# Optimization experiments

Hardware: AMD Instinct MI355X
Metric: run time of the kernel (lower is better)

The kernel has to match this reference:

```python
"""One inference step (DEPTH layers) of a hybrid chunk-causal streaming encoder.

Each layer is a single pre-RMSNorm mixer sub-layer with three parallel branches
fed by ONE combined input projection of the normalised input:
  A: chunk-band softmax attention (8 heads x 64, QK-norm, clipped relative-position
     bias per head); frame t reads its own chunk and the previous 8 chunks.
  B: gated linear attention (GLA, 4 heads, key dim 64, value dim 128, low-rank
     rank-16 forget gate, tau=16), per-token causal recurrence evaluated in
     blocks of 16 frames carried by lax.scan; per-head RMS output norm.
  M: cross-attention (4 heads x 64, QK-norm) into 256 memory tokens.
Every branch output is multiplied by a SiLU gate path from the same projection,
lifted to D_MODEL by its own up-projection, the three are merged with per-channel
sigmoid gates (also from the combined projection), then one output projection
and a residual add.

Inputs:
  x_prompt    (BATCH, SEQ, D_MODEL)        first SEQ frames of BATCH new streams
  x_sample    (DEC_BATCH, DEC_SEQ, D_MODEL) next frames of DEC_BATCH running streams
  mem_prompt  (BATCH, 256, D_MODEL)        memory tokens of the prompt group
  cache_a_k, cache_a_v (DEPTH, DEC_BATCH, min(512, PAST_LEN), 8, 64)  chunk-band K/V rows
  state_gla   (DEPTH, DEC_BATCH, 4, 64, 128) GLA recurrent state
  cache_mem_k, cache_mem_v (DEPTH, DEC_BATCH, 256, 4, 64)  memory keys / values
  + weights (leading DEPTH axis).
Output tuple:
  (y_prompt (BATCH, SEQ, D_MODEL),
   y_sample (DEC_BATCH, DEC_SEQ, D_MODEL),
   new_a_k_prompt, new_a_v_prompt (DEPTH, BATCH, min(512, SEQ), 8, 64),
   new_gla_prompt (DEPTH, BATCH, 4, 64, 128),
   new_mem_k_prompt, new_mem_v_prompt (DEPTH, BATCH, 256, 4, 64),
   new_a_k_sample, new_a_v_sample (DEPTH, DEC_BATCH, DEC_SEQ, 8, 64),
   new_gla_sample (DEPTH, DEC_BATCH, 4, 64, 128))
"""
import jax, jax.numpy as jnp
from jax import lax
import numpy as np

D_MODEL = 1024
BATCH = 2
SEQ = 8192
DEPTH = 1
DEC_BATCH = 32
DEC_SEQ = 16
PAST_LEN = 1024

CHUNK = 64
LEFT_CHUNKS = 8
HEAD_DIM = 64
H_A = 8
W_A = H_A * HEAD_DIM
REL_CLIP = 128
H_B = 4
DK_B = 64
DV_B = 128
W_BK = H_B * DK_B
W_BV = H_B * DV_B
GATE_RANK = 16
GATE_TAU = 16.0
GLA_BLOCK = 16
N_MEM = 256
H_M = 4
W_M = H_M * HEAD_DIM
EPS = 1e-6
IN_SIZES = (W_A, W_A, W_A, W_A, W_BK, W_BK, W_BV, GATE_RANK, W_BV, W_M, W_M, D_MODEL, D_MODEL, D_MODEL)
D_IN = sum(IN_SIZES)


def rms_norm(x, g):
    xf = x.astype(jnp.float32)
    y = xf * lax.rsqrt(jnp.mean(xf * xf, axis=-1, keepdims=True) + EPS)
    return (y * g.astype(jnp.float32)).astype(x.dtype)


def split_heads(z, n):
    return z.reshape(*z.shape[:-1], n, z.shape[-1] // n)


def rel_bias_lookup(table, dist):
    return table[:, jnp.clip(dist, -REL_CLIP, REL_CLIP) + REL_CLIP].astype(jnp.float32)


def band_attention_prompt(q, k, v, table):
    b, t, h, hd = q.shape
    nc = t // CHUNK
    band = (LEFT_CHUNKS + 1) * CHUNK
    qc = q.reshape(b, nc, CHUNK, h, hd)
    pad = ((0, 0), (LEFT_CHUNKS * CHUNK, 0), (0, 0), (0, 0))
    idx = jnp.arange(nc)[:, None] + jnp.arange(LEFT_CHUNKS + 1)[None, :]
    kc = jnp.pad(k, pad).reshape(b, nc + LEFT_CHUNKS, CHUNK, h, hd)[:, idx].reshape(b, nc, band, h, hd)
    vc = jnp.pad(v, pad).reshape(b, nc + LEFT_CHUNKS, CHUNK, h, hd)[:, idx].reshape(b, nc, band, h, hd)
    dist = (LEFT_CHUNKS * CHUNK + jnp.arange(CHUNK))[:, None] - jnp.arange(band)[None, :]
    bias = rel_bias_lookup(table, dist)
    valid = jnp.repeat(idx >= LEFT_CHUNKS, CHUNK, axis=1)
    s = jnp.einsum('bnqhd,bnkhd->bnhqk', qc, kc).astype(jnp.float32) * (hd ** -0.5) + bias[None, None]
    s = jnp.where(valid[None, :, None, None, :], s, -jnp.inf)
    p = jax.nn.softmax(s, axis=-1).astype(v.dtype)
    o = jnp.einsum('bnhqk,bnkhd->bnqhd', p, vc)
    return o.reshape(b, t, h * hd)


def band_attention_step(q, k_new, v_new, k_past, v_past, table):
    b, s_len, h, hd = q.shape
    L = k_past.shape[1]
    kk = jnp.concatenate([k_past, k_new], axis=1)
    vv = jnp.concatenate([v_past, v_new], axis=1)
    dist = (L + jnp.arange(s_len))[:, None] - jnp.arange(L + s_len)[None, :]
    bias = rel_bias_lookup(table, dist)
    s = jnp.einsum('bqhd,bkhd->bhqk', q, kk).astype(jnp.float32) * (hd ** -0.5) + bias[None]
    p = jax.nn.softmax(s, axis=-1).astype(vv.dtype)
    o = jnp.einsum('bhqk,bkhd->bqhd', p, vv)
    return o.reshape(b, s_len, h * hd)


def memory_attention(q, mk, mv):
    b, t, h, hd = q.shape
    s = jnp.einsum('bqhd,bmhd->bhqm', q, mk).astype(jnp.float32) * (hd ** -0.5)
    p = jax.nn.softmax(s, axis=-1).astype(mv.dtype)
    return jnp.einsum('bhqm,bmhd->bqhd', p, mv).reshape(b, t, h * hd)


def gla_scan(q, k, v, log_a, s0):
    b, t, h, _ = q.shape
    pad = (-t) % GLA_BLOCK

    def blocks(z):
        z = jnp.pad(z.astype(jnp.float32), ((0, 0), (0, pad), (0, 0), (0, 0)))
        return z.reshape(b, -1, GLA_BLOCK, h, z.shape[-1]).transpose(1, 0, 3, 2, 4)

    causal = jnp.tril(jnp.ones((GLA_BLOCK, GLA_BLOCK), dtype=bool))

    def step(S, blk):
        qi, ki, vi, ai = blk
        cum = jnp.cumsum(ai, axis=-2)
        last = cum[..., -1:, :]
        diff = jnp.where(causal[:, :, None], cum[..., :, None, :] - cum[..., None, :, :], -jnp.inf)
        att = jnp.einsum('bhtd,bhsd,bhtsd->bhts', qi, ki, jnp.exp(diff))
        o = jnp.einsum('bhts,bhsv->bhtv', att, vi) + jnp.einsum('bhtd,bhdv->bhtv', qi * jnp.exp(cum), S)
        S = S * jnp.exp(last)[..., 0, :, None] + jnp.einsum('bhsd,bhsv->bhdv', ki * jnp.exp(last - cum), vi)
        return S, o

    S, o = lax.scan(step, s0.astype(jnp.float32), (blocks(q), blocks(k), blocks(v), blocks(log_a)))
    o = o.transpose(1, 0, 3, 2, 4).reshape(b, -1, h, v.shape[-1])[:, :t]
    return o.astype(v.dtype), S.astype(s0.dtype)


def memory_kv(mem, g_mem, w_mem_kv, g_km):
    mh = rms_norm(mem, g_mem)
    mk, mv = jnp.split(mh @ w_mem_kv, 2, axis=-1)
    return rms_norm(split_heads(mk, H_M), g_km), split_heads(mv, H_M)


def hybrid_layer(x, attend_a, mem_k, mem_v, s0, norm_in, w_in, g_qa, g_ka, rel_bias,
                 w_gate2, b_gate, g_gla_out, g_qm, w_up_a, w_up_b, w_up_m, w_out):
    b, t, _ = x.shape
    h = rms_norm(x, norm_in)
    proj = h @ w_in
    (qa, ka, va, za, qb, kb, vb, glr, zb, qm, zm, gate_a, gate_b, gate_m) = jnp.split(
        proj, np.cumsum(IN_SIZES)[:-1].tolist(), axis=-1)
    qa = rms_norm(split_heads(qa, H_A), g_qa)
    ka = rms_norm(split_heads(ka, H_A), g_ka)
    va = split_heads(va, H_A)
    out_a = attend_a(qa, ka, va, rel_bias)
    log_a = jax.nn.log_sigmoid((glr @ w_gate2 + b_gate).astype(jnp.float32)) / GATE_TAU
    o_b, s_new = gla_scan(split_heads(qb, H_B) * (DK_B ** -0.5), split_heads(kb, H_B),
                          split_heads(vb, H_B), split_heads(log_a, H_B), s0)
    out_b = rms_norm(o_b, g_gla_out).reshape(b, t, W_BV)
    out_m = memory_attention(rms_norm(split_heads(qm, H_M), g_qm), mem_k, mem_v)
    u = (jax.nn.sigmoid(gate_a) * ((out_a * jax.nn.silu(za)) @ w_up_a)
         + jax.nn.sigmoid(gate_b) * ((out_b * jax.nn.silu(zb)) @ w_up_b)
         + jax.nn.sigmoid(gate_m) * ((out_m * jax.nn.silu(zm)) @ w_up_m))
    return x + u @ w_out, ka, va, s_new


def setup_inputs(seed: int = 0) -> dict:
    key = jax.random.key(seed)
    ks = iter(jax.random.split(key, 32))

    def nrm(shape, scale):
        return jax.random.normal(next(ks), shape, jnp.float32) * scale

    a_keep = min(LEFT_CHUNKS * CHUNK, PAST_LEN)
    return {
        "x_prompt": nrm((BATCH, SEQ, D_MODEL), 1.0),
        "x_sample": nrm((DEC_BATCH, DEC_SEQ, D_MODEL), 1.0),
        "mem_prompt": nrm((BATCH, N_MEM, D_MODEL), 1.0),
        "cache_a_k": nrm((DEPTH, DEC_BATCH, a_keep, H_A, HEAD_DIM), 1.0),
        "cache_a_v": nrm((DEPTH, DEC_BATCH, a_keep, H_A, HEAD_DIM), 1.0),
        "state_gla": nrm((DEPTH, DEC_BATCH, H_B, DK_B, DV_B), 1.0),
        "cache_mem_k": nrm((DEPTH, DEC_BATCH, N_MEM, H_M, HEAD_DIM), 1.0),
        "cache_mem_v": nrm((DEPTH, DEC_BATCH, N_MEM, H_M, HEAD_DIM), 1.0),
        "norm_in": 1.0 + nrm((DEPTH, D_MODEL), 0.02),
        "w_in": nrm((DEPTH, D_MODEL, D_IN), D_MODEL ** -0.5),
        "g_qa": 1.0 + nrm((DEPTH, HEAD_DIM), 0.02),
        "g_ka": 1.0 + nrm((DEPTH, HEAD_DIM), 0.02),
        "rel_bias": nrm((DEPTH, H_A, 2 * REL_CLIP + 1), 0.5),
        "w_gate2": nrm((DEPTH, GATE_RANK, W_BK), GATE_RANK ** -0.5),
        "b_gate": nrm((DEPTH, W_BK), 0.1),
        "g_gla_out": 1.0 + nrm((DEPTH, DV_B), 0.02),
        "g_mem": 1.0 + nrm((DEPTH, D_MODEL), 0.02),
        "w_mem_kv": nrm((DEPTH, D_MODEL, 2 * W_M), D_MODEL ** -0.5),
        "g_qm": 1.0 + nrm((DEPTH, HEAD_DIM), 0.02),
        "g_km": 1.0 + nrm((DEPTH, HEAD_DIM), 0.02),
        "w_up_a": nrm((DEPTH, W_A, D_MODEL), W_A ** -0.5),
        "w_up_b": nrm((DEPTH, W_BV, D_MODEL), W_BV ** -0.5),
        "w_up_m": nrm((DEPTH, W_M, D_MODEL), W_M ** -0.5),
        "w_out": nrm((DEPTH, D_MODEL, D_MODEL), 0.5 * D_MODEL ** -0.5),
    }


def reference(x_prompt, x_sample, mem_prompt, cache_a_k, cache_a_v, state_gla, cache_mem_k,
              cache_mem_v, norm_in, w_in, g_qa, g_ka, rel_bias, w_gate2, b_gate, g_gla_out,
              g_mem, w_mem_kv, g_qm, g_km, w_up_a, w_up_b, w_up_m, w_out):
    xp, xs = x_prompt, x_sample
    keep_p = min(LEFT_CHUNKS * CHUNK, x_prompt.shape[1])
    akp, avp, sgp, mkp, mvp, aks, avs, sgs = [], [], [], [], [], [], [], []
    for l in range(DEPTH):
        weights = (norm_in[l], w_in[l], g_qa[l], g_ka[l], rel_bias[l], w_gate2[l], b_gate[l],
                   g_gla_out[l], g_qm[l], w_up_a[l], w_up_b[l], w_up_m[l], w_out[l])
        mk, mv = memory_kv(mem_prompt, g_mem[l], w_mem_kv[l], g_km[l])
        s0 = jnp.zeros((xp.shape[0], H_B, DK_B, DV_B), state_gla.dtype)
        xp, ka, va, sp = hybrid_layer(xp, band_attention_prompt, mk, mv, s0, *weights)
        akp.append(ka[:, -keep_p:])
        avp.append(va[:, -keep_p:])
        sgp.append(sp)
        mkp.append(mk)
        mvp.append(mv)
        past_k, past_v = cache_a_k[l], cache_a_v[l]
        attend_step = lambda q, k, v, tab: band_attention_step(q, k, v, past_k, past_v, tab)
        xs, ka_s, va_s, ss = hybrid_layer(xs, attend_step, cache_mem_k[l], cache_mem_v[l],
                                          state_gla[l], *weights)
        aks.append(ka_s)
        avs.append(va_s)
        sgs.append(ss)
    return (xp, xs, jnp.stack(akp), jnp.stack(avp), jnp.stack(sgp), jnp.stack(mkp), jnp.stack(mvp),
            jnp.stack(aks), jnp.stack(avs), jnp.stack(sgs))
```

## Files before the change

kernel.hip:

```cpp
#include <hip/hip_runtime.h>
#include <hip/hip_cooperative_groups.h>
#include <cstdio>
#include <cstdint>
namespace cg = cooperative_groups;

#define LAS __attribute__((address_space(3)))
#define DI __device__ __forceinline__
typedef unsigned short bf16_t;
typedef short bf16x8 __attribute__((ext_vector_type(8)));
typedef float f32x2 __attribute__((ext_vector_type(2)));
typedef float f32x4 __attribute__((ext_vector_type(4)));
typedef float f32x16 __attribute__((ext_vector_type(16)));
typedef unsigned u32x2 __attribute__((ext_vector_type(2)));
typedef unsigned u32x4 __attribute__((ext_vector_type(4)));
typedef __bf16 bf2v __attribute__((ext_vector_type(2)));

DI unsigned pk2(float a, float b) { f32x2 v = {a, b}; bf2v r = __builtin_convertvector(v, bf2v); return __builtin_bit_cast(unsigned, r); }
DI bf16_t f2bf(float a) { return (bf16_t)(pk2(a, 0.f) & 0xffffu); }
DI float bf2f(bf16_t v) { return __uint_as_float(((unsigned)v) << 16); }
DI float bflo(unsigned w) { return __uint_as_float(w << 16); }
DI float bfhi(unsigned w) { return __uint_as_float(w & 0xffff0000u); }
DI u32x4 pack8(f32x4 a, f32x4 b) { u32x4 w; w.x = pk2(a[0], a[1]); w.y = pk2(a[2], a[3]); w.z = pk2(b[0], b[1]); w.w = pk2(b[2], b[3]); return w; }
#define MFMA32(a, b, c) __builtin_amdgcn_mfma_f32_32x32x16_bf16((a), (b), (c), 0, 0, 0)
#define LDS_WAIT() asm volatile("s_waitcnt lgkmcnt(0)" ::: "memory")
// ... 329 lines not shown
                        }
                        *(u32x4*)(ub + 32 * bj) = pack8(v0, v1);
                    }
                }
            }
        }
    } else {
#pragma unroll
        for (int ai = 0; ai < 2; ++ai) {
            f32x4 xv[4][2][2];
#pragma unroll
            for (int m = 0; m < 4; ++m) {
                const int r = u.pm * 256 + rl0 + 128 * ai + 16 * m;
                const float* xr = (r < T_P ? p.x_prompt + (size_t)r * 1024 : p.x_sample + (size_t)(r - T_P) * 1024) + u.coff + cl0;
#pragma unroll
                for (int bj = 0; bj < 2; ++bj)
#pragma unroll
                    for (int n = 0; n < 2; ++n) xv[m][bj][n] = *(const f32x4*)(xr + 32 * bj + 4 * n);
            }
#pragma unroll
            for (int m = 0; m < 4; ++m) {
                const int r = u.pm * 256 + rl0 + 128 * ai + 16 * m;
                float* yr = p.out + O_Y + (size_t)r * 1024 + u.coff + cl0;
#pragma unroll
                for (int bj = 0; bj < 2; ++bj)
#pragma unroll
                    for (int n = 0; n < 2; ++n) *(f32x4*)(yr + 32 * bj + 4 * n) = acc[ai][bj][m][n] + xv[m][bj][n];
            }
        }
    }
}

template <int PH>
DI void gemm_phase(const Params& p, LAS unsigned char* lds, int mode) {
    int tid = threadIdx.x; asm volatile("" : "+v"(tid));
    const int wid = __builtin_amdgcn_readfirstlane(tid >> 6), lane = tid & 63, wr = wid >> 2, wc = wid & 3, fr = lane & 15, fq = lane >> 4;
    int rA[2], rB[2], c2[2];
#pragma unroll
    for (int i = 0; i < 2; ++i) { int R, C; stage_rc(tid * 16 + i * 8192, R, C); rA[i] = R; rB[i] = (R & ~31) + perm32(R & 31); c2[i] = C * 2; }
    const unsigned ldsw = (unsigned)wid * 1024u;
    const int aoff = lds_byte(wr * 64 + fr, fq * 8), boff = lds_byte(wc * 32 + fr, fq * 8);
#define G_SA(b, h) (((b) * 2 + (h)) * HTB)
#define G_SB(b, h) ((4 + (b) * 2 + (h)) * HTB)
#define G_STAGE(bufoff, gbase, rows, ldbv) do { _Pragma("unroll") for (int _i = 0; _i < 2; ++_i) \
        __builtin_amdgcn_global_load_lds((const unsigned*)((const char*)(gbase) + (unsigned)((rows)[_i] * (ldbv) + c2[_i])), (LAS unsigned*)(lds + (bufoff) + ldsw + _i * 8192), 16, 0, 0); } while (0)
#define G_LDA(dst, b, h) do { _Pragma("unroll") for (int m = 0; m < 4; ++m) _Pragma("unroll") for (int k = 0; k < 2; ++k) dst[m][k] = *(const LAS bf16x8*)(lds + G_SA(b, h) + aoff + m * 2048 + k * 1024); } while (0)
#define G_LDB(dst, b, h) do { _Pragma("unroll") for (int n = 0; n < 2; ++n) _Pragma("unroll") for (int k = 0; k < 2; ++k) dst[n][k] = *(const LAS bf16x8*)(lds + G_SB(b, h) + boff + n * 2048 + k * 1024); } while (0)
#define G_MMA(ai, bj, At, Bt) do { __builtin_amdgcn_s_setprio(1); _Pragma("unroll") for (int m = 0; m < 4; ++m) _Pragma("unroll") for (int n = 0; n < 2; ++n) _Pragma("unroll") for (int k = 0; k < 2; ++k) \
        acc[ai][bj][m][n] = __builtin_amdgcn_mfma_f32_16x16x32_bf16(Bt[n][k], At[m][k], acc[ai][bj][m][n], 0, 0, 0); __builtin_amdgcn_s_setprio(0); } while (0)
#define G_WAIT_V(n) asm volatile("s_waitcnt vmcnt(" #n ")" ::: "memory")
#define G_WAIT_L(n) asm volatile("s_waitcnt lgkmcnt(" #n ")" ::: "memory")
#define G_BAR __builtin_amdgcn_s_barrier()
#define G_SCHED __builtin_amdgcn_sched_barrier(0)
    Unit cur, nxt; int ui = 0;
    if (!get_unit<PH>(p, 0, cur, mode)) return;
    f32x4 acc[2][2][4][2];
#pragma unroll
    for (int a = 0; a < 2; ++a)
#pragma unroll
        for (int b = 0; b < 2; ++b)
#pragma unroll
            for (int m = 0; m < 4; ++m)
#pragma unroll
                for (int n = 0; n < 2; ++n) acc[a][b][m][n] = (f32x4){0.f, 0.f, 0.f, 0.f};
    bf16x8 At[4][2], B0[2][2], B1[2][2];
    const char* cA = cur.A; const char* cB = cur.B; int cl = cur.ldb; size_t ch = (size_t)128 * cl;
    if (GEMM_SP2) {
        G_STAGE(G_SB(0, 0), cB, rB, cl); G_STAGE(G_SB(0, 1), cB + ch, rB, cl); G_STAGE(G_SA(0, 0), cA, rA, cl); G_STAGE(G_SA(0, 1), cA + ch, rA, cl);
        if (wr == 1) G_BAR;
        G_WAIT_V(2); G_BAR;
        G_STAGE(G_SB(1, 0), cB + 128, rB, cl); G_STAGE(G_SA(1, 0), cA + 128, rA, cl); G_STAGE(G_SB(1, 1), cB + ch + 128, rB, cl);
        G_WAIT_V(6); G_BAR;
    } else {
        G_STAGE(G_SB(0, 0), cB, rB, cl); G_STAGE(G_SA(0, 0), cA, rA, cl); G_STAGE(G_SB(0, 1), cB + ch, rB, cl); G_STAGE(G_SA(0, 1), cA + ch, rA, cl);
        if (wr == 1) G_BAR;
        G_WAIT_V(4); G_BAR;
        G_STAGE(G_SB(1, 0), cB + 128, rB, cl); G_STAGE(G_SA(1, 0), cA + 128, rA, cl); G_STAGE(G_SB(1, 1), cB + ch + 128, rB, cl);
        G_WAIT_V(6); G_BAR;
    }
    for (;;) {
        const bool has_next = get_unit<PH>(p, ui + 1, nxt, mode);
        const char* nA = has_next ? nxt.A : cA; const char* nB = has_next ? nxt.B : cB; const int nl = has_next ? nxt.ldb : cl; const size_t nh = (size_t)128 * nl;
        const int nt = cur.nt;
        for (int t = 0; t < nt; t += 2) {
            const bool last = (t == nt - 2);
            const char* a1 = cA + (size_t)(t + 1) * 128;
            const char* a2 = last ? nA : cA + (size_t)(t + 2) * 128; const char* b2 = last ? nB : cB + (size_t)(t + 2) * 128;
            const int l2 = last ? nl : cl; const size_t h2 = last ? nh : ch;
            const char* a3 = a2 + 128; const char* b3 = b2 + 128;
            if (GEMM_SP2) {
                G_LDB(B0, 0, 0); G_LDB(B1, 0, 1); G_SCHED; G_LDA(At, 0, 0); G_STAGE(G_SA(1, 1), a1 + ch, rA, cl);
                G_WAIT_V(8); G_WAIT_L(0); G_BAR; G_MMA(0, 0, At, B0); G_MMA(0, 1, At, B1); G_BAR; G_SCHED;
                G_LDA(At, 0, 1); G_STAGE(G_SB(0, 0), b2, rB, l2); G_STAGE(G_SB(0, 1), b2 + h2, rB, l2); G_STAGE(G_SA(0, 0), a2, rA, l2);
                G_WAIT_V(8); G_WAIT_L(0); G_BAR; G_MMA(1, 0, At, B0); G_MMA(1, 1, At, B1); G_BAR; G_SCHED;
                G_LDB(B0, 1, 0); G_LDB(B1, 1, 1); G_SCHED; G_LDA(At, 1, 0); G_STAGE(G_SA(0, 1), a2 + h2, rA, l2);
                G_WAIT_V(8); G_WAIT_L(0); G_BAR; G_MMA(0, 0, At, B0); G_MMA(0, 1, At, B1); G_BAR; G_SCHED;
                G_LDA(At, 1, 1); G_STAGE(G_SB(1, 0), b3, rB, l2); G_STAGE(G_SB(1, 1), b3 + h2, rB, l2); G_STAGE(G_SA(1, 0), a3, rA, l2);
                G_WAIT_V(8); G_WAIT_L(0); G_BAR; G_MMA(1, 0, At, B0); G_MMA(1, 1, At, B1); G_BAR; G_SCHED;
            } else {
                G_LDB(B0, 0, 0); G_SCHED; G_LDA(At, 0, 0); G_STAGE(G_SA(1, 1), a1 + ch, rA, cl);
                G_WAIT_L(8); G_BAR; G_WAIT_L(0); G_MMA(0, 0, At, B0); G_BAR; G_SCHED;
                G_LDB(B1, 0, 1); G_STAGE(G_SB(0, 0), b2, rB, l2);
                G_BAR; G_WAIT_L(0); G_MMA(0, 1, At, B1); G_BAR;
                G_LDA(At, 0, 1); G_STAGE(G_SA(0, 0), a2, rA, l2);
                G_BAR; G_WAIT_L(0); G_MMA(1, 0, At, B0); G_BAR; G_SCHED;
                G_STAGE(G_SB(0, 1), b2 + h2, rB, l2);
                G_WAIT_V(6); G_BAR; G_MMA(1, 1, At, B1); G_BAR;
                G_LDB(B0, 1, 0); G_SCHED; G_LDA(At, 1, 0); G_STAGE(G_SA(0, 1), a2 + h2, rA, l2);
                G_WAIT_L(8); G_BAR; G_WAIT_L(0); G_MMA(0, 0, At, B0); G_BAR; G_SCHED;
                G_LDB(B1, 1, 1); G_STAGE(G_SB(1, 0), b3, rB, l2);
                G_BAR; G_WAIT_L(0); G_MMA(0, 1, At, B1); G_BAR;
                G_LDA(At, 1, 1); G_STAGE(G_SA(1, 0), a3, rA, l2);
                G_BAR; G_WAIT_L(0); G_MMA(1, 0, At, B0); G_BAR; G_SCHED;
                G_STAGE(G_SB(1, 1), b3 + h2, rB, l2);
                G_WAIT_V(6); G_BAR; G_MMA(1, 1, At, B1); G_BAR;
            }
        }
        if (GEMM_ALIGN) { if (wr == 0) G_BAR; }
        epilogue<PH>(p, acc, cur, wr, wc, fr, fq);
        if (!has_next) break;
#pragma unroll
        for (int a = 0; a < 2; ++a)
#pragma unroll
            for (int b = 0; b < 2; ++b)
#pragma unroll
                for (int m = 0; m < 4; ++m)
#pragma unroll
                    for (int n = 0; n < 2; ++n) acc[a][b][m][n] = (f32x4){0.f, 0.f, 0.f, 0.f};
        cur = nxt; cA = nA; cB = nB; cl = nl; ch = nh; ++ui;
        if (GEMM_ALIGN) { if (wr == 1) G_BAR; }
    }
    G_WAIT_V(0);
    if (!GEMM_ALIGN) { if (wr == 0) G_BAR; }
    G_BAR;
}

DI void transpose_item(const float* W, int ldw, bf16_t* WT, int ldt, LAS float* scr, int lane) {
    float tv[32];
#pragma unroll
    for (int i = 0; i < 32; ++i) tv[i] = W[(size_t)(2 * i + (lane >> 5)) * ldw + (lane & 31)];
#pragma unroll
    for (int i = 0; i < 32; ++i) scr[(2 * i + (lane >> 5)) * 33 + (lane & 31)] = tv[i];
    LDS_WAIT();
    const int c = lane & 7;
#pragma unroll
    for (int j = 0; j < 4; ++j) {
        const int n = (lane >> 3) + 8 * j; const LAS float* s = scr + (8 * c) * 33 + n;
        u32x4 o; o.x = pk2(s[0 * 33], s[1 * 33]); o.y = pk2(s[2 * 33], s[3 * 33]); o.z = pk2(s[4 * 33], s[5 * 33]); o.w = pk2(s[6 * 33], s[7 * 33]);
        *(u32x4*)(WT + (size_t)n * ldt + 8 * c) = o;
    }
    LDS_WAIT();
}

DI float wave_sum(float v) {
#pragma unroll
    for (int o = 1; o < 64; o <<= 1) v += __shfl_xor(v, o);
    return v;
}

DI void rows_job(const float* src, const float* g, bf16_t* dst, int nrows, int woff, int gw, int NGW, int lane) {
    int s0 = gw - woff; if (s0 < 0) s0 += NGW;
    for (int r0 = s0; r0 < nrows; r0 += 4 * NGW) {
        f32x4 v[4][4];
#pragma unroll
        for (int q = 0; q < 4; ++q) {
            const int r = r0 + q * NGW;
            if (r < nrows) {
#pragma unroll
                for (int j = 0; j < 4; ++j) v[q][j] = ((const f32x4*)(src + (size_t)r * 1024))[lane + 64 * j]; }
        }
#pragma unroll
        for (int q = 0; q < 4; ++q) {
            const int r = r0 + q * NGW;
            if (r < nrows) {
                float ssum = 0.f;
#pragma unroll
                for (int j = 0; j < 4; ++j) ssum += (v[q][j][0] * v[q][j][0] + v[q][j][1] * v[q][j][1]) + (v[q][j][2] * v[q][j][2] + v[q][j][3] * v[q][j][3]);
                const float rstd = rsqrtf(wave_sum(ssum) * (1.f / 1024.f) + EPS);
#pragma unroll
                for (int j = 0; j < 4; ++j) { const f32x4 gg = ((const f32x4*)g)[lane + 64 * j]; u32x2 w; w.x = pk2(v[q][j][0] * rstd * gg[0], v[q][j][1] * rstd * gg[1]); w.y = pk2(v[q][j][2] * rstd * gg[2], v[q][j][3] * rstd * gg[3]); ((u32x2*)(dst + (size_t)r * 1024))[lane + 64 * j] = w; }
            }
        }
    }
}

DI int lgrp(int g) { return 2 * (g & 3) + (g >> 2); }

DI void p0_prep(const Params& p, LAS unsigned char* lds) {
    int tid = threadIdx.x; asm volatile("" : "+v"(tid));
    const int lane = tid & 63, wid = __builtin_amdgcn_readfirstlane(tid >> 6);
    const int gw = blockIdx.x * 8 + wid, NGW = gridDim.x * 8;
    unsigned char* ws = p.ws;
    LAS float* scr = (LAS float*)(lds + wid * 8448);
    constexpr int J1 = 28 * 128, J2 = J1 + 256, J3 = J2 + 256, J4 = J3 + 256, J5 = J4 + 128, J6 = J5 + 512;
    for (int it = gw; it < J6; it += NGW) {
        if (it < J1) {
            int t = it >> 7; const int rem = it & 127, g = rem >> 4, kb = rem & 15; if (t >= 12) t += 1;
            const bool sw = (t == 4 || t == 5 || t == 10 || t == 11);
            const int src = (t < 12 ? 256 * t : 256 * (t - 1) + 16) + 32 * (sw ? g : lgrp(g));
            transpose_item(p.w_in + (size_t)(64 * kb) * 7184 + src, 7184, (bf16_t*)(ws + OFF_WINT) + (size_t)(t * 256 + 32 * g) * 1024 + 64 * kb, 1024, scr, lane);
        } else if (it < J2) {
            const int j = it - J1, t = j >> 7, rem = j & 127, g = rem >> 4, kb = rem & 15;
            const int src = 256 * t + 32 * (t ? g : lgrp(g));
            transpose_item(p.w_mem_kv + (size_t)(64 * kb) * 512 + src, 512, (bf16_t*)(ws + OFF_WMEM) + (size_t)(t * 256 + 32 * g) * 1024 + 64 * kb, 1024, scr, lane);
        } else if (it < J4) {
            const int j0 = it - J2, which = j0 >> 8, j = j0 & 255, t = j >> 6, rem = j & 63, g = rem >> 3, kb = rem & 7;
            const float* W = which ? p.w_up_b : p.w_up_a;
            transpose_item(W + (size_t)(64 * kb) * 1024 + 256 * t + 32 * lgrp(g), 1024, (bf16_t*)(ws + (which ? OFF_WUPB : OFF_WUPA)) + (size_t)(t * 256 + 32 * g) * 512 + 64 * kb, 512, scr, lane);
        } else if (it < J5) {
            const int j = it - J4, t = j >> 5, rem = j & 31, g = rem >> 2, kb = rem & 3;
            transpose_item(p.w_up_m + (size_t)(64 * kb) * 1024 + 256 * t + 32 * lgrp(g), 1024, (bf16_t*)(ws + OFF_WUPM) + (size_t)(t * 256 + 32 * g) * 256 + 64 * kb, 256, scr, lane);
        } else {
            const int j = it - J5, t = j >> 7, rem = j & 127, g = rem >> 4, kb = rem & 15;
            transpose_item(p.w_out + (size_t)(64 * kb) * 1024 + 256 * t + 32 * lgrp(g), 1024, (bf16_t*)(ws + OFF_WOUT) + (size_t)(t * 256 + 32 * g) * 1024 + 64 * kb, 1024, scr, lane);
        }
    }
    rows_job(p.x_prompt, p.norm_in, (bf16_t*)(ws + OFF_H), T_P, 0, gw, NGW, lane);
    rows_job(p.x_sample, p.norm_in, (bf16_t*)(ws + OFF_H) + (size_t)T_P * 1024, 512, 0, gw, NGW, lane);
    rows_job(p.mem_prompt, p.g_mem, (bf16_t*)(ws + OFF_MEMH), 512, 512, gw, NGW, lane);
    if (tid < 128) {
        for (int j = tid * gridDim.x + blockIdx.x; j < 32768; j += 128 * gridDim.x) {
            const int prow = j >> 7, kc = j & 127;
            const int g = prow >> 5, l = 32 * lgrp(g) + (prow & 31);
            float w2[16];
#pragma unroll
            for (int r = 0; r < 16; ++r) w2[r] = p.w_gate2[r * 256 + l];
            float o[8];
#pragma unroll
            for (int kk = 0; kk < 8; ++kk) {
                const f32x4* wr4 = (const f32x4*)(p.w_in + (size_t)(8 * kc + kk) * 7184 + 3072);
                float sacc = 0.f;
#pragma unroll
                for (int q = 0; q < 4; ++q) { const f32x4 v = wr4[q]; sacc += v[0] * w2[4 * q] + v[1] * w2[4 * q + 1] + v[2] * w2[4 * q + 2] + v[3] * w2[4 * q + 3]; }
                o[kk] = sacc;
            }
            u32x4 w; w.x = pk2(o[0], o[1]); w.y = pk2(o[2], o[3]); w.z = pk2(o[4], o[5]); w.w = pk2(o[6], o[7]);
            *(u32x4*)((bf16_t*)(ws + OFF_WINT) + (size_t)(12 * 256 + prow) * 1024 + 8 * kc) = w;
        }
    }
}

DI void p0_caches(const Params& p, LAS unsigned char* lds, int rank, int nblk) {
    int tid = threadIdx.x; asm volatile("" : "+v"(tid));
    const int lane = tid & 63, wid = __builtin_amdgcn_readfirstlane(tid >> 6);
    const int gw = rank * 8 + wid, NGW = nblk * 8;
    unsigned char* ws = p.ws;
    LAS float* scr = (LAS float*)(lds + wid * 8448);
    for (int it = gw; it < 4096 + 1024; it += NGW) {
        if (it < 4096) {
            const int sb = it >> 7, rem = it & 127, ng = rem >> 3, kb = rem & 7;
            transpose_item(p.cache_a_v + (size_t)sb * 262144 + (size_t)(64 * kb) * 512 + 32 * ng, 512, (bf16_t*)(ws + OFF_VST) + (size_t)(sb * 512 + 32 * ng) * 528 + 64 * kb, 528, scr, lane);
        } else {
            const int j = it - 4096, sb = j >> 5, rem = j & 31, ng = rem >> 2, kb = rem & 3;
            transpose_item(p.cache_mem_v + (size_t)sb * 65536 + (size_t)(64 * kb) * 256 + 32 * ng, 256, (bf16_t*)(ws + OFF_MVST) + (size_t)(sb * 256 + 32 * ng) * 256 + 64 * kb, 256, scr, lane);
        }
    }
    const int gt = rank * 512 + tid, NGT = nblk * 512;
    for (int e0 = gt; e0 < 1048576; e0 += 4 * NGT) {
        f32x4 a[4][2];
#pragma unroll
        for (int q = 0; q < 4; ++q) { const int e = e0 + q * NGT; if (e < 1048576) { const f32x4* sp = (const f32x4*)(p.cache_a_k + (size_t)e * 8); a[q][0] = sp[0]; a[q][1] = sp[1]; } }
#pragma unroll
        for (int q = 0; q < 4; ++q) { const int e = e0 + q * NGT; if (e < 1048576) *(u32x4*)((bf16_t*)(ws + OFF_KS) + (size_t)(e >> 15) * 528 * 512 + (size_t)(e & 32767) * 8) = pack8(a[q][0], a[q][1]); }
    }
    for (int e0 = gt; e0 < 262144; e0 += 2 * NGT) {
        f32x4 a[2][2];
#pragma unroll
        for (int q = 0; q < 2; ++q) { const int e = e0 + q * NGT; if (e < 262144) { const f32x4* sp = (const f32x4*)(p.cache_mem_k + (size_t)e * 8); a[q][0] = sp[0]; a[q][1] = sp[1]; } }
#pragma unroll
        for (int q = 0; q < 2; ++q) { const int e = e0 + q * NGT; if (e < 262144) *(u32x4*)((bf16_t*)(ws + OFF_MKS) + (size_t)e * 8) = pack8(a[q][0], a[q][1]); }
    }
}

struct AttnItem { const bf16_t* q; int qld; int nq; const bf16_t* k; int kld; const bf16_t* vt; int vtld; int nkb; int nkeys; const LAS float* bias; int qpos0; bf16_t* zo; int zold; };

DI void attn_block(const AttnItem& it, int key0, int qi, int hh, const bf16x8 (&bq)[4], LAS unsigned char* Kl, LAS unsigned char* Vl, unsigned kr, unsigned vr,
                   float& mrun, float& lsum, f32x16& o0, f32x16& o1) {
    f32x16 s;
#pragma unroll
    for (int r = 0; r < 16; ++r) s[r] = 0.f;
    bf16x8 akf[4];
#pragma unroll
    for (int kk = 0; kk < 4; ++kk) akf[kk] = *(const LAS bf16x8*)(Kl + kr + kk * 32);
    __builtin_amdgcn_sched_barrier(0);
#pragma unroll
    for (int kk = 0; kk < 4; ++kk) s = MFMA32(akf[kk], bq[kk], s);
    u32x2 vfr[2][2][2];
#pragma unroll
    for (int ks = 0; ks < 2; ++ks) {
        vfr[0][ks][0] = *(const LAS u32x2*)(Vl + vr + ks * 32); vfr[0][ks][1] = *(const LAS u32x2*)(Vl + vr + ks * 32 + 16);
        vfr[1][ks][0] = *(const LAS u32x2*)(Vl + vr + 2560 + ks * 32); vfr[1][ks][1] = *(const LAS u32x2*)(Vl + vr + 2560 + ks * 32 + 16);
    }
    __builtin_amdgcn_sched_barrier(0);
    if (it.bias) {
        const int d0 = it.qpos0 - key0;
        if (d0 - 31 >= 128) {
            const float bc = it.bias[256];
#pragma unroll
            for (int r = 0; r < 16; ++r) s[r] += bc;
        } else {
#pragma unroll
            for (int r = 0; r < 16; ++r) {
                int d = d0 + qi - ((r & 3) + 8 * (r >> 2) + 4 * hh);
                d = d < -128 ? -128 : (d > 128 ? 128 : d);
                s[r] += it.bias[d + 128];
            }
        }
    }
    if (key0 + 32 > it.nkeys) {
#pragma unroll
        for (int r = 0; r < 16; ++r) if (key0 + (r & 3) + 8 * (r >> 2) + 4 * hh >= it.nkeys) s[r] = -1e30f;
    }
    float mx = s[0];
#pragma unroll
    for (int r = 1; r < 16; ++r) mx = fmaxf(mx, s[r]);
    mx = fmaxf(mx, __shfl_xor(mx, 32));
    const float mnew = fmaxf(mrun, mx);
    const float alpha = __builtin_amdgcn_exp2f(mrun - mnew);
    mrun = mnew;
    float rs = 0.f;
#pragma unroll
    for (int r = 0; r < 16; ++r) { s[r] = __builtin_amdgcn_exp2f(s[r] - mnew); rs += s[r]; }
    lsum = lsum * alpha + rs;
#pragma unroll
    for (int r = 0; r < 16; ++r) { o0[r] *= alpha; o1[r] *= alpha; }
#pragma unroll
    for (int ks = 0; ks < 2; ++ks) {
        u32x4 pw; pw.x = pk2(s[8 * ks], s[8 * ks + 1]); pw.y = pk2(s[8 * ks + 2], s[8 * ks + 3]); pw.z = pk2(s[8 * ks + 4], s[8 * ks + 5]); pw.w = pk2(s[8 * ks + 6], s[8 * ks + 7]);
        const bf16x8 pb = __builtin_bit_cast(bf16x8, pw);
        const u32x2 a00 = vfr[0][ks][0], a01 = vfr[0][ks][1];
        const u32x2 a10 = vfr[1][ks][0], a11 = vfr[1][ks][1];
        u32x4 a0; a0.x = a00.x; a0.y = a00.y; a0.z = a01.x; a0.w = a01.y;
        u32x4 a1; a1.x = a10.x; a1.y = a10.y; a1.z = a11.x; a1.w = a11.y;
        o0 = MFMA32(__builtin_bit_cast(bf16x8, a0), pb, o0);
        o1 = MFMA32(__builtin_bit_cast(bf16x8, a1), pb, o1);
    }
}

DI void attn_item(const AttnItem& it, LAS unsigned char* wl, int lane) {
    const int qi = lane & 31, hh = lane >> 5;
    const int qr = qi < it.nq ? qi : it.nq - 1;
    bf16x8 bq[4];
#pragma unroll
    for (int kk = 0; kk < 4; ++kk) bq[kk] = *(const bf16x8*)(it.q + (size_t)qr * it.qld + 16 * kk + 8 * hh);
    float mrun = -1e30f, lsum = 0.f;
    f32x16 o0, o1;
#pragma unroll
    for (int r = 0; r < 16; ++r) { o0[r] = 0.f; o1[r] = 0.f; }
    const int krow = lane >> 3, kch = lane & 7, vrow = lane >> 2, vch = lane & 3;
    const bf16_t* kg = it.k + (size_t)krow * it.kld + 8 * kch;
    const bf16_t* vg = it.vt + (size_t)vrow * it.vtld + 8 * vch;
    LAS unsigned char* Kl = wl; LAS unsigned char* Vl = wl + 4608;
    const unsigned kw = krow * 144 + kch * 16, vw = vrow * 80 + vch * 16;
    const unsigned kr = qi * 144 + hh * 16, vr = qi * 80 + hh * 8;
    u32x4 kA[4], vA[4], kB[4], vB[4];
#define ATT_LOAD(KR, VR, kb_) do { _Pragma("unroll") for (int i = 0; i < 4; ++i) { KR[i] = *(const u32x4*)(kg + (size_t)(32 * (kb_) + 8 * i) * it.kld); VR[i] = *(const u32x4*)(vg + (size_t)(16 * i) * it.vtld + 32 * (kb_)); } } while (0)
#define ATT_STORE(KR, VR) do { _Pragma("unroll") for (int i = 0; i < 4; ++i) { *(LAS u32x4*)(Kl + kw + i * 1152) = KR[i]; *(LAS u32x4*)(Vl + vw + i * 1280) = VR[i]; } } while (0)
    ATT_LOAD(kA, vA, 0);
    if (it.nkb > 1) ATT_LOAD(kB, vB, 1);
    for (int kb = 0; kb < it.nkb; kb += 2) {
        ATT_STORE(kA, vA);
        if (kb + 2 < it.nkb) ATT_LOAD(kA, vA, kb + 2);
        attn_block(it, 32 * kb, qi, hh, bq, Kl, Vl, kr, vr, mrun, lsum, o0, o1);
        if (kb + 1 < it.nkb) {
            ATT_STORE(kB, vB);
            if (kb + 3 < it.nkb) ATT_LOAD(kB, vB, kb + 3);
            attn_block(it, 32 * kb + 32, qi, hh, bq, Kl, Vl, kr, vr, mrun, lsum, o0, o1);
        }
    }
#undef ATT_LOAD
#undef ATT_STORE
    lsum += __shfl_xor(lsum, 32);
    const float inv = __fdividef(1.f, lsum);
    if (qi < it.nq) {
        bf16_t* zr = it.zo + (size_t)qi * it.zold + 4 * hh;
#pragma unroll
        for (int g = 0; g < 4; ++g) {
            { const u32x2 z = *(const u32x2*)(zr + 8 * g); u32x2 w;
              w.x = pk2(o0[4 * g] * inv * bflo(z.x), o0[4 * g + 1] * inv * bfhi(z.x)); w.y = pk2(o0[4 * g + 2] * inv * bflo(z.y), o0[4 * g + 3] * inv * bfhi(z.y));
              *(u32x2*)(zr + 8 * g) = w; }
            { const u32x2 z = *(const u32x2*)(zr + 32 + 8 * g); u32x2 w;
              w.x = pk2(o1[4 * g] * inv * bflo(z.x), o1[4 * g + 1] * inv * bfhi(z.x)); w.y = pk2(o1[4 * g + 2] * inv * bflo(z.y), o1[4 * g + 3] * inv * bfhi(z.y));
              *(u32x2*)(zr + 32 + 8 * g) = w; }
        }
    }
    LDS_WAIT();
}

DI void gla_local(const Params& p, int item, LAS unsigned char* wl, int lane) {
    unsigned char* ws = p.ws;
    const int c = item & 127, bh = item >> 7, h = bh & 3, b = bh >> 2;
    const int t0 = b * 8192 + 64 * c;
    const float* la = (const float*)(ws + OFF_LOGA) + (size_t)t0 * 256 + h * 64 + lane;
    const bf16_t* kb = (const bf16_t*)(ws + OFF_KB) + (size_t)t0 * 256 + h * 64 + lane;
    float lav[64]; bf16_t kvv[64];
#pragma unroll
    for (int t = 0; t < 64; ++t) { lav[t] = la[t * 256]; kvv[t] = kb[t * 256]; }
    __builtin_amdgcn_sched_barrier(0);
    float tot = 0.f;
#pragma unroll
    for (int t = 0; t < 64; ++t) tot += lav[t];
    float cum = 0.f;
#pragma unroll
    for (int t = 0; t < 64; ++t) {
        cum += lav[t];
        const float kh = bf2f(kvv[t]) * __expf(tot - cum);
        *(LAS bf16_t*)(wl + lane * 144 + 2 * t) = f2bf(kh);
    }
    ((float*)(ws + OFF_DEC))[item * 64 + lane] = __expf(tot);
    LDS_WAIT();
    const int qi = lane & 31, hh = lane >> 5;
    bf16x8 bk[2][4];
#pragma unroll
    for (int dkb = 0; dkb < 2; ++dkb)
#pragma unroll
        for (int ks = 0; ks < 4; ++ks) bk[dkb][ks] = *(const LAS bf16x8*)(wl + (32 * dkb + qi) * 144 + (16 * ks + 8 * hh) * 2);
    float* so = p.out + O_Y + (size_t)item * 8192;
#pragma unroll 1
    for (int dvb = 0; dvb < 4; ++dvb) {
        const bf16_t* vrow = (const bf16_t*)(ws + OFF_VBT) + (size_t)item * 8192 + (size_t)((dvb * 8 + hh) * 32 + qi) * 8;
        f32x16 a0, a1;
#pragma unroll
        for (int r = 0; r < 16; ++r) { a0[r] = 0.f; a1[r] = 0.f; }
        bf16x8 av[4];
#pragma unroll
        for (int ks = 0; ks < 4; ++ks) av[ks] = *(const bf16x8*)(vrow + 512 * ks);
        __builtin_amdgcn_sched_barrier(0);
#pragma unroll
        for (int ks = 0; ks < 4; ++ks) { a0 = MFMA32(av[ks], bk[0][ks], a0); a1 = MFMA32(av[ks], bk[1][ks], a1); }
#pragma unroll
        for (int r = 0; r < 16; ++r) { const int dv = 32 * dvb + (r & 3) + 8 * (r >> 2) + 4 * hh; so[dv * 64 + qi] = a0[r]; so[dv * 64 + 32 + qi] = a1[r]; }
    }
    LDS_WAIT();
}

template <bool SAMPLE>
DI void gla_out(const Params& p, int item, int tbsel, LAS unsigned char* wl, int lane) {
    unsigned char* ws = p.ws;
    int b = 0, h, c = 0, t0, sb = 0;
    if (SAMPLE) { sb = item >> 2; h = item & 3; t0 = T_P + 16 * sb; }
    else { c = item & 127; const int bh = item >> 7; h = bh & 3; b = bh >> 2; t0 = b * 8192 + 64 * c; }
    const float* la = (const float*)(ws + OFF_LOGA) + (size_t)t0 * 256 + h * 64 + lane;
    const bf16_t* qb = (const bf16_t*)(ws + OFF_QB) + (size_t)t0 * 256 + h * 64 + lane;
    const bf16_t* kb = (const bf16_t*)(ws + OFF_KB) + (size_t)t0 * 256 + h * 64 + lane;
    LAS unsigned char* Qs = wl; LAS unsigned char* Ks = wl + 9216;
    float cum = 0.f;
    constexpr int HB = SAMPLE ? 16 : 32;
    const int tb = SAMPLE ? 0 : tbsel;
    const int nhalf = SAMPLE ? 1 : tb + 1;
#pragma unroll 1
    for (int hf = 0; hf < nhalf; ++hf) {
        float lav[HB]; bf16_t qvv[HB], kvv[HB];
#pragma unroll
        for (int t = 0; t < HB; ++t) { lav[t] = la[(hf * 32 + t) * 256]; qvv[t] = qb[(hf * 32 + t) * 256]; kvv[t] = kb[(hf * 32 + t) * 256]; }
#pragma unroll
        for (int t = 0; t < HB; ++t) {
            cum += lav[t];
            const float qv = bf2f(qvv[t]) * __expf(cum), kv = bf2f(kvv[t]) * __expf(-cum);
            *(LAS bf16_t*)(Qs + (hf * 32 + t) * 144 + 2 * lane) = f2bf(qv);
            *(LAS bf16_t*)(Ks + (hf * 32 + t) * 144 + 2 * lane) = f2bf(kv);
        }
    }
    if (SAMPLE) {
#pragma unroll
        for (int t = 16; t < 32; ++t) { *(LAS bf16_t*)(Qs + t * 144 + 2 * lane) = 0; *(LAS bf16_t*)(Ks + t * 144 + 2 * lane) = 0; }
    }
    const float tot = cum;
    const int qi = lane & 31, hh = lane >> 5;
    bf16x8 sa[4][4]; u32x2 vf[2][2][4][2];
    if (!SAMPLE) {
#pragma unroll
        for (int dvb = 0; dvb < 4; ++dvb)
#pragma unroll
            for (int kk = 0; kk < 4; ++kk) sa[dvb][kk] = *(const bf16x8*)((const bf16_t*)(p.out + O_SPB) + (size_t)item * 8192 + (size_t)(((dvb * 4 + kk) * 2 + hh) * 32 + qi) * 8);
#pragma unroll
        for (int sbk = 0; sbk < 2; ++sbk) if (sbk <= tb) {
#pragma unroll
            for (int ks = 0; ks < 2; ++ks)
#pragma unroll
                for (int dvb = 0; dvb < 4; ++dvb) {
                    const bf16_t* vp = (const bf16_t*)(ws + OFF_VBT) + (size_t)item * 8192 + (size_t)((dvb * 8 + 4 * sbk + 2 * ks) * 32 + qi) * 8 + 4 * hh;
                    vf[sbk][ks][dvb][0] = *(const u32x2*)vp; vf[sbk][ks][dvb][1] = *(const u32x2*)(vp + 256);
                }
        }
// ... 374 lines not shown
```

Baseline: 670.6 us.

## Transpose weights in 64x64 tiles and drop attention LDS prefetch barriers

The weight prep phase for w_in and w_mem_kv now transposes 64x64 tiles per wave instead of 64x32, writing two destination column groups per item. This halves the item count and widens the global reads to full 64-lane rows, at the cost of more LDS scratch per wave and more registers. Separately, the attention block no longer preloads K and V fragments into registers behind sched_barriers. It now loads them inline next to their MFMAs and leaves the interleaving to the compiler.

After: 667.4 us. About the same (-0.5%).

```diff
diff --git a/kernel.hip b/kernel.hip
--- a/kernel.hip
+++ b/kernel.hip
@@ -505,6 +505,25 @@
     LDS_WAIT();
 }
 
+DI void transpose_item64(const float* W, int ldw, bf16_t* WT0, bf16_t* WT1, int ldt, LAS float* scr, int lane) {
+    float tv[64];
+#pragma unroll
+    for (int i = 0; i < 64; ++i) tv[i] = W[(size_t)i * ldw + lane];
+    __builtin_amdgcn_sched_barrier(0);
+#pragma unroll
+    for (int i = 0; i < 64; ++i) scr[i * 65 + lane] = tv[i];
+    LDS_WAIT();
+    const int c = lane & 7;
+#pragma unroll
+    for (int j = 0; j < 8; ++j) {
+        const int n = (lane >> 3) + 8 * j; const LAS float* sp = scr + (8 * c) * 65 + n;
+        u32x4 o; o.x = pk2(sp[0 * 65], sp[1 * 65]); o.y = pk2(sp[2 * 65], sp[3 * 65]); o.z = pk2(sp[4 * 65], sp[5 * 65]); o.w = pk2(sp[6 * 65], sp[7 * 65]);
+        bf16_t* dst = (j < 4 ? WT0 + (size_t)n * ldt : WT1 + (size_t)(n - 32) * ldt) + 8 * c;
+        *(u32x4*)dst = o;
+    }
+    LDS_WAIT();
+}
+
 DI float wave_sum(float v) {
 #pragma unroll
     for (int o = 1; o < 64; o <<= 1) v += __shfl_xor(v, o);
@@ -544,18 +563,20 @@
     const int lane = tid & 63, wid = __builtin_amdgcn_readfirstlane(tid >> 6);
     const int gw = blockIdx.x * 8 + wid, NGW = gridDim.x * 8;
     unsigned char* ws = p.ws;
-    LAS float* scr = (LAS float*)(lds + wid * 8448);
-    constexpr int J1 = 28 * 128, J2 = J1 + 256, J3 = J2 + 256, J4 = J3 + 256, J5 = J4 + 128, J6 = J5 + 512;
+    LAS float* scr = (LAS float*)(lds + wid * 18432);
+    constexpr int J1 = 28 * 64, J2 = J1 + 128, J3 = J2 + 256, J4 = J3 + 256, J5 = J4 + 128, J6 = J5 + 512;
+    LAS float* scr64 = (LAS float*)(lds + wid * 18432);
     for (int it = gw; it < J6; it += NGW) {
         if (it < J1) {
-            int t = it >> 7; const int rem = it & 127, g = rem >> 4, kb = rem & 15; if (t >= 12) t += 1;
+            int t = it >> 6; const int rem = it & 63, wcq = rem >> 4, kb = rem & 15; if (t >= 12) t += 1;
             const bool sw = (t == 4 || t == 5 || t == 10 || t == 11);
-            const int src = (t < 12 ? 256 * t : 256 * (t - 1) + 16) + 32 * (sw ? g : lgrp(g));
-            transpose_item(p.w_in + (size_t)(64 * kb) * 7184 + src, 7184, (bf16_t*)(ws + OFF_WINT) + (size_t)(t * 256 + 32 * g) * 1024 + 64 * kb, 1024, scr, lane);
+            const int src = (t < 12 ? 256 * t : 256 * (t - 1) + 16) + 64 * wcq;
+            bf16_t* base = (bf16_t*)(ws + OFF_WINT) + (size_t)(t * 256) * 1024 + 64 * kb;
+            transpose_item64(p.w_in + (size_t)(64 * kb) * 7184 + src, 7184, base + (size_t)(sw ? 64 * wcq : 32 * wcq) * 1024, base + (size_t)(sw ? 64 * wcq + 32 : 128 + 32 * wcq) * 1024, 1024, scr64, lane);
         } else if (it < J2) {
-            const int j = it - J1, t = j >> 7, rem = j & 127, g = rem >> 4, kb = rem & 15;
-            const int src = 256 * t + 32 * (t ? g : lgrp(g));
-            transpose_item(p.w_mem_kv + (size_t)(64 * kb) * 512 + src, 512, (bf16_t*)(ws + OFF_WMEM) + (size_t)(t * 256 + 32 * g) * 1024 + 64 * kb, 1024, scr, lane);
+            const int j = it - J1, t = j >> 6, rem = j & 63, wcq = rem >> 4, kb = rem & 15;
+            bf16_t* base = (bf16_t*)(ws + OFF_WMEM) + (size_t)(t * 256) * 1024 + 64 * kb;
+            transpose_item64(p.w_mem_kv + (size_t)(64 * kb) * 512 + 256 * t + 64 * wcq, 512, base + (size_t)(t ? 64 * wcq : 32 * wcq) * 1024, base + (size_t)(t ? 64 * wcq + 32 : 128 + 32 * wcq) * 1024, 1024, scr64, lane);
         } else if (it < J4) {
             const int j0 = it - J2, which = j0 >> 8, j = j0 & 255, t = j >> 6, rem = j & 63, g = rem >> 3, kb = rem & 7;
             const float* W = which ? p.w_up_b : p.w_up_a;
@@ -632,19 +653,8 @@
     f32x16 s;
 #pragma unroll
     for (int r = 0; r < 16; ++r) s[r] = 0.f;
-    bf16x8 akf[4];
-#pragma unroll
-    for (int kk = 0; kk < 4; ++kk) akf[kk] = *(const LAS bf16x8*)(Kl + kr + kk * 32);
-    __builtin_amdgcn_sched_barrier(0);
-#pragma unroll
-    for (int kk = 0; kk < 4; ++kk) s = MFMA32(akf[kk], bq[kk], s);
-    u32x2 vfr[2][2][2];
-#pragma unroll
-    for (int ks = 0; ks < 2; ++ks) {
-        vfr[0][ks][0] = *(const LAS u32x2*)(Vl + vr + ks * 32); vfr[0][ks][1] = *(const LAS u32x2*)(Vl + vr + ks * 32 + 16);
-        vfr[1][ks][0] = *(const LAS u32x2*)(Vl + vr + 2560 + ks * 32); vfr[1][ks][1] = *(const LAS u32x2*)(Vl + vr + 2560 + ks * 32 + 16);
-    }
-    __builtin_amdgcn_sched_barrier(0);
+#pragma unroll
+    for (int kk = 0; kk < 4; ++kk) { const bf16x8 ak = *(const LAS bf16x8*)(Kl + kr + kk * 32); s = MFMA32(ak, bq[kk], s); }
     if (it.bias) {
         const int d0 = it.qpos0 - key0;
         if (d0 - 31 >= 128) {
@@ -681,8 +691,8 @@
     for (int ks = 0; ks < 2; ++ks) {
         u32x4 pw; pw.x = pk2(s[8 * ks], s[8 * ks + 1]); pw.y = pk2(s[8 * ks + 2], s[8 * ks + 3]); pw.z = pk2(s[8 * ks + 4], s[8 * ks + 5]); pw.w = pk2(s[8 * ks + 6], s[8 * ks + 7]);
         const bf16x8 pb = __builtin_bit_cast(bf16x8, pw);
-        const u32x2 a00 = vfr[0][ks][0], a01 = vfr[0][ks][1];
-        const u32x2 a10 = vfr[1][ks][0], a11 = vfr[1][ks][1];
+        const u32x2 a00 = *(const LAS u32x2*)(Vl + vr + ks * 32), a01 = *(const LAS u32x2*)(Vl + vr + ks * 32 + 16);
+        const u32x2 a10 = *(const LAS u32x2*)(Vl + vr + 2560 + ks * 32), a11 = *(const LAS u32x2*)(Vl + vr + 2560 + ks * 32 + 16);
         u32x4 a0; a0.x = a00.x; a0.y = a00.y; a0.z = a01.x; a0.w = a01.y;
         u32x4 a1; a1.x = a10.x; a1.y = a10.y; a1.z = a11.x; a1.w = a11.y;
         o0 = MFMA32(__builtin_bit_cast(bf16x8, a0), pb, o0);
```
